# Performance work log

Hardware: AMD Instinct MI355X
Metric: run time of the kernel (lower is better)

The kernel has to match this reference:

```python
import jax, jax.numpy as jnp
from jax import lax
import numpy as np

D_MODEL = 1024
BATCH = 8
SEQ = 2048
DEPTH = 1

CONV_DIM = D_MODEL // 2
CONV_WIDTH = 3
N_HEADS = 8
HEAD_DIM = 64
N_KV_GROUPS = 2
HEADS_PER_GROUP = N_HEADS // N_KV_GROUPS
NSA_DIM = N_HEADS * HEAD_DIM
KV_DIM = N_KV_GROUPS * HEAD_DIM
ROPE_DIM = HEAD_DIM // 4
ROPE_THETA = 500000.0
CMP_BLOCK = 32
CMP_STRIDE = 16
CMP_HIDDEN = 2 * HEAD_DIM
SEL_BLOCK = 64
N_SEL = 16
WINDOW = 512
Q_BLOCK = 128
SEL_Q_CHUNK = 64
N_NSA_BRANCHES = 3
D_FF = 4 * D_MODEL
ALPHA = (2 * DEPTH) ** 0.25
BETA = (8 * DEPTH) ** -0.25
LN_EPS = 1e-5
NEG = -1e30
FORCE = 1e9

IN_SPLITS = (CONV_DIM, CONV_DIM, CONV_DIM, NSA_DIM,
             KV_DIM, KV_DIM, KV_DIM, KV_DIM, KV_DIM, KV_DIM,
             N_HEADS * N_NSA_BRANCHES, D_MODEL, D_MODEL)
N_IN = sum(IN_SPLITS)


def layer_norm(x, g, b):
    xf = x.astype(jnp.float32)
    mu = xf.mean(-1, keepdims=True)
    var = jnp.square(xf - mu).mean(-1, keepdims=True)
    y = (xf - mu) * lax.rsqrt(var + LN_EPS)
    return (y * g.astype(jnp.float32) + b.astype(jnp.float32)).astype(x.dtype)


def masked_softmax(s, mask):
    s = jnp.where(mask, s.astype(jnp.float32), NEG)
    m = s.max(-1, keepdims=True)
    e = jnp.where(mask, jnp.exp(s - m), 0.0)
    return e / jnp.maximum(e.sum(-1, keepdims=True), 1e-30)


def rope_tables(seq):
    inv = ROPE_THETA ** (-jnp.arange(0, ROPE_DIM, 2, dtype=jnp.float32) / ROPE_DIM)
    ang = jnp.arange(seq, dtype=jnp.float32)[:, None] * inv[None, :]
    return jnp.cos(ang), jnp.sin(ang)


def partial_rope(x, cos, sin):
    half = ROPE_DIM // 2
    shape = (cos.shape[0],) + (1,) * (x.ndim - 3) + (half,)
    c = cos.reshape(shape).astype(x.dtype)
    s = sin.reshape(shape).astype(x.dtype)
    x1, x2, rest = x[..., :half], x[..., half:ROPE_DIM], x[..., ROPE_DIM:]
    return jnp.concatenate([x1 * c - x2 * s, x2 * c + x1 * s, rest], axis=-1)


def short_conv_mixer(h, b_gate, c_gate, conv_w):
    u = c_gate * h
    y = lax.conv_general_dilated(u, conv_w, window_strides=(1,),
                                 padding=[(CONV_WIDTH - 1, 0)],
                                 dimension_numbers=('NWC', 'WIO', 'NWC'),
                                 feature_group_count=CONV_DIM)
    return b_gate * y


def compress(kv, pe, w1, w2):
    nc = (kv.shape[1] - CMP_BLOCK) // CMP_STRIDE + 1
    idx = jnp.arange(nc)[:, None] * CMP_STRIDE + jnp.arange(CMP_BLOCK)[None, :]
    blocks = kv[:, idx] + pe[:, None, :].astype(kv.dtype)
    hid = jax.nn.gelu(jnp.einsum('bnlgd,ldh->bngh', blocks, w1))
    return jnp.einsum('bngh,hd->bngd', hid, w2)


def cmp_to_sel_matrix(nc, ns):
    start = np.arange(nc)[:, None] * CMP_STRIDE
    s0 = np.arange(ns)[None, :] * SEL_BLOCK
    return jnp.asarray(((start < s0 + SEL_BLOCK) & (start + CMP_BLOCK > s0)).astype(np.float32))


def nsa_attention(q, k_cmp, v_cmp, k_sel, v_sel, k_win, v_win, gate_logits,
                  pe_k, wk1, wk2, pe_v, wv1, wv2, cos, sin):
    B, S = q.shape[0], q.shape[1]
    G, Z, Dh = N_KV_GROUPS, HEADS_PER_GROUP, HEAD_DIM
    scale = Dh ** -0.5
    t = jnp.arange(S)
    q = q.reshape(B, S, G, Z, Dh)
    k_cmp, v_cmp, k_sel, v_sel, k_win, v_win = [
        a.reshape(B, S, G, Dh) for a in (k_cmp, v_cmp, k_sel, v_sel, k_win, v_win)]
    q_rot = partial_rope(q, cos, sin)
    k_sel = partial_rope(k_sel, cos, sin)
    k_win = partial_rope(k_win, cos, sin)

    kc = compress(k_cmp, pe_k, wk1, wk2)
    vc = compress(v_cmp, pe_v, wv1, wv2)
    nc = kc.shape[1]
    s_c = jnp.einsum('bsgzd,bngd->bgzsn', q, kc) * scale
    blk_end = jnp.arange(nc) * CMP_STRIDE + CMP_BLOCK - 1
    p_c = masked_softmax(s_c, blk_end[None, :] <= t[:, None])
    o_cmp = jnp.einsum('bgzsn,bngd->bsgzd', p_c, vc)

    ns = S // SEL_BLOCK
    n_sel = min(N_SEL, ns)
    imp = jnp.einsum('bgzsn,nj->bgsj', p_c, cmp_to_sel_matrix(nc, ns))
    jblk = jnp.arange(ns)[None, :]
    cur = (t // SEL_BLOCK)[:, None]
    forced = (jblk == 0) | (jblk == cur) | (jblk == cur - 1)
    imp = jnp.where(jblk <= cur, jnp.where(forced, FORCE, imp), NEG)
    vals, sel_idx = lax.top_k(imp, n_sel)
    sel_ok = vals > 0.5 * NEG

    kb = k_sel.reshape(B, ns, SEL_BLOCK, G, Dh).transpose(0, 3, 1, 2, 4)
    vb = v_sel.reshape(B, ns, SEL_BLOCK, G, Dh).transpose(0, 3, 1, 2, 4)
    nq = S // SEL_Q_CHUNK
    gather = jax.vmap(jax.vmap(lambda a, i: a[i]))

    def sel_chunk(args):
        qc, ic, okc, tc = args
        kg = gather(kb, ic)
        vg = gather(vb, ic)
        s = jnp.einsum('bcgzd,bgcnld->bgzcnl', qc, kg) * scale
        kpos = ic[..., None] * SEL_BLOCK + jnp.arange(SEL_BLOCK)
        mask = okc[..., None] & (kpos <= tc[:, None, None])
        nk = n_sel * SEL_BLOCK
        p = masked_softmax(s.reshape(B, G, Z, SEL_Q_CHUNK, nk),
                           mask.reshape(B, G, 1, SEL_Q_CHUNK, nk))
        return jnp.einsum('bgzck,bgckd->bcgzd', p, vg.reshape(B, G, SEL_Q_CHUNK, nk, Dh))

    o_sel = lax.map(sel_chunk, (
        q_rot.reshape(B, nq, SEL_Q_CHUNK, G, Z, Dh).transpose(1, 0, 2, 3, 4, 5),
        sel_idx.reshape(B, G, nq, SEL_Q_CHUNK, n_sel).transpose(2, 0, 1, 3, 4),
        sel_ok.reshape(B, G, nq, SEL_Q_CHUNK, n_sel).transpose(2, 0, 1, 3, 4),
        t.reshape(nq, SEL_Q_CHUNK)))
    o_sel = o_sel.transpose(1, 0, 2, 3, 4, 5).reshape(B, S, G, Z, Dh)

    nqb = S // Q_BLOCK
    nb = WINDOW // Q_BLOCK + 1

    def band(a):
        ap = jnp.pad(a, ((0, 0), (WINDOW, 0), (0, 0), (0, 0)))
        ab = ap.reshape(B, (S + WINDOW) // Q_BLOCK, Q_BLOCK, G, Dh)
        return jnp.concatenate([ab[:, j:j + nqb] for j in range(nb)], axis=2)

    kw = band(k_win)
    vw = band(v_win)
    qw = q_rot.reshape(B, nqb, Q_BLOCK, G, Z, Dh)
    s_w = jnp.einsum('biqgzd,bikgd->bgziqk', qw, kw) * scale
    qpos = t.reshape(nqb, Q_BLOCK)
    kpos = jnp.arange(nqb)[:, None] * Q_BLOCK - WINDOW + jnp.arange(nb * Q_BLOCK)[None, :]
    diff = qpos[:, :, None] - kpos[:, None, :]
    wmask = (kpos[:, None, :] >= 0) & (diff >= 0) & (diff < WINDOW)
    p_w = masked_softmax(s_w, wmask)
    o_win = jnp.einsum('bgziqk,bikgd->biqgzd', p_w, vw).reshape(B, S, G, Z, Dh)

    g = jax.nn.sigmoid(gate_logits.astype(jnp.float32)).reshape(B, S, G, Z, N_NSA_BRANCHES)
    o = g[..., 0:1] * o_cmp + g[..., 1:2] * o_sel + g[..., 2:3] * o_win
    return o.reshape(B, S, NSA_DIM).astype(q.dtype)


def hybrid_layer(x, w_in, conv_w, w_conv_out, pe_k_cmp, w_k_cmp1, w_k_cmp2,
                 pe_v_cmp, w_v_cmp1, w_v_cmp2, w_nsa_out, w_o, ln1_g, ln1_b,
                 w_up, w_down, ln2_g, ln2_b, cos, sin):
    proj = x @ w_in
    offs = np.cumsum(IN_SPLITS)[:-1].tolist()
    (h, b_gate, c_gate, q, k_cmp, v_cmp, k_sel, v_sel, k_win, v_win,
     nsa_gates, g_conv, g_nsa) = jnp.split(proj, offs, axis=-1)
    y_conv = short_conv_mixer(h, b_gate, c_gate, conv_w) @ w_conv_out
    y_nsa = nsa_attention(q, k_cmp, v_cmp, k_sel, v_sel, k_win, v_win, nsa_gates,
                          pe_k_cmp, w_k_cmp1, w_k_cmp2, pe_v_cmp, w_v_cmp1, w_v_cmp2,
                          cos, sin) @ w_nsa_out
    mixed = jax.nn.sigmoid(g_conv) * y_conv + jax.nn.sigmoid(g_nsa) * y_nsa
    x = layer_norm(ALPHA * x + mixed @ w_o, ln1_g, ln1_b)
    ff = jnp.square(jax.nn.relu(x @ w_up)) @ w_down
    return layer_norm(ALPHA * x + ff, ln2_g, ln2_b)


def setup_inputs(seed: int = 0) -> dict:
    key = jax.random.key(seed)
    ks = jax.random.split(key, 20)
    nrm = lambda k, shape, s: jax.random.normal(k, shape, jnp.float32) * s
    L = DEPTH
    return {
        "x": nrm(ks[0], (BATCH, SEQ, D_MODEL), 1.0),
        "w_in": nrm(ks[1], (L, D_MODEL, N_IN), D_MODEL ** -0.5),
        "conv_w": nrm(ks[2], (L, CONV_WIDTH, 1, CONV_DIM), CONV_WIDTH ** -0.5),
        "w_conv_out": nrm(ks[3], (L, CONV_DIM, D_MODEL), CONV_DIM ** -0.5),
        "pe_k_cmp": nrm(ks[4], (L, CMP_BLOCK, HEAD_DIM), 0.5),
        "w_k_cmp1": nrm(ks[5], (L, CMP_BLOCK, HEAD_DIM, CMP_HIDDEN), (CMP_BLOCK * HEAD_DIM) ** -0.5),
        "w_k_cmp2": nrm(ks[6], (L, CMP_HIDDEN, HEAD_DIM), CMP_HIDDEN ** -0.5),
        "pe_v_cmp": nrm(ks[7], (L, CMP_BLOCK, HEAD_DIM), 0.5),
        "w_v_cmp1": nrm(ks[8], (L, CMP_BLOCK, HEAD_DIM, CMP_HIDDEN), (CMP_BLOCK * HEAD_DIM) ** -0.5),
        "w_v_cmp2": nrm(ks[9], (L, CMP_HIDDEN, HEAD_DIM), CMP_HIDDEN ** -0.5),
        "w_nsa_out": nrm(ks[10], (L, NSA_DIM, D_MODEL), NSA_DIM ** -0.5),
        "w_o": nrm(ks[11], (L, D_MODEL, D_MODEL), BETA * D_MODEL ** -0.5),
        "ln1_g": 1.0 + nrm(ks[12], (L, D_MODEL), 0.02),
        "ln1_b": nrm(ks[13], (L, D_MODEL), 0.02),
        "w_up": nrm(ks[14], (L, D_MODEL, D_FF), D_MODEL ** -0.5),
        "w_down": nrm(ks[15], (L, D_FF, D_MODEL), BETA * D_FF ** -0.5),
        "ln2_g": 1.0 + nrm(ks[16], (L, D_MODEL), 0.02),
        "ln2_b": nrm(ks[17], (L, D_MODEL), 0.02),
    }


def reference(x, w_in, conv_w, w_conv_out, pe_k_cmp, w_k_cmp1, w_k_cmp2,
              pe_v_cmp, w_v_cmp1, w_v_cmp2, w_nsa_out, w_o, ln1_g, ln1_b,
              w_up, w_down, ln2_g, ln2_b):
    cos, sin = rope_tables(x.shape[1])
    for l in range(DEPTH):
        x = hybrid_layer(x, w_in[l], conv_w[l], w_conv_out[l], pe_k_cmp[l], w_k_cmp1[l],
                         w_k_cmp2[l], pe_v_cmp[l], w_v_cmp1[l], w_v_cmp2[l], w_nsa_out[l],
                         w_o[l], ln1_g[l], ln1_b[l], w_up[l], w_down[l], ln2_g[l], ln2_b[l],
                         cos, sin)
    return x
```

## Files before the change

### kernel.hip

```cpp
#include <hip/hip_runtime.h>
#include <hip/hip_cooperative_groups.h>
#include <cstdio>
#include <cstdint>
namespace cg = cooperative_groups;
namespace pg8 {
#define PG8_LAS __attribute__((address_space(3)))
typedef unsigned short bf16_t;
typedef short bf16x8 __attribute__((ext_vector_type(8)));
typedef float f32x4 __attribute__((ext_vector_type(4)));
typedef unsigned u32x4 __attribute__((ext_vector_type(4)));
constexpr int BM = 256, BK = 64, HALF = 128, HTB = HALF * BK * 2  , STAGE_BYTES = 8 * HTB, NXCD = 8, WGM = 8;

__host__ __device__ __forceinline__ int lds_byte(int r, int c) { const int st = (r >> 4) * 2 + (c >> 5), rr = r & 15, cc = c & 31, ob = rr * 64 + cc * 2; return st * 1024 + (ob ^ (((ob >> 9) & 1) << 5)); }
__host__ __device__ __forceinline__ void stage_rc(int b, int& R, int& C) { const int st = b / 1024, sb = b % 1024, swz = sb ^ (((sb >> 9) & 1) << 5); R = (st >> 1) * 16 + swz / 64; C = (st & 1) * 32 + (swz % 64) / 2; }
__host__ __device__ __forceinline__ int perm32(int rho) { const int n = rho >> 4, i = rho & 15; return 8 * (i >> 2) + 4 * n + (i & 3); }

struct Unit { int pm, pn; };
struct Gemm { const bf16_t* A; const bf16_t* Bt; int M, N, K; };

struct StaticOrder {
    int nM, nN, nwg, G, c;
    __host__ __device__ void init(int M, int N, int G_, int c_) { nM = M / BM; nN = N / BM; nwg = nM * nN; G = G_; c = c_; }
    __host__ __device__ bool next(int i, Unit& u) const {
        const long L = (long)i * G + c; if (L >= nwg) return false;
        int wgid = (int)L; { const int q = nwg / NXCD, r = nwg % NXCD, xcd = wgid % NXCD, off = wgid / NXCD; wgid = (xcd < r ? xcd * (q + 1) : r * (q + 1) + (xcd - r) * q) + off; }
        const int nig = WGM * nN, gid = wgid / nig, fm = gid * WGM, gsz = (nM - fm) < WGM ? (nM - fm) : WGM;
        u.pm = fm + ((wgid % nig) % gsz); u.pn = (wgid % nig) / gsz; return true;
    }
    __device__ __forceinline__ void a_ready(const Unit&) const {}
    __device__ __forceinline__ void done(const Unit&) const {}
};

__device__ __forceinline__ unsigned cvt_pk_bf16(float lo, float hi) { unsigned r; asm volatile("v_cvt_pk_bf16_f32 %0, %1, %2" : "=v"(r) : "v"(lo), "v"(hi)); return r; }
typedef float f32x2 __attribute__((ext_vector_type(2)));
template <class Epi, class Sched, bool ALIGN_EPI = false, bool SP2 = false>
__device__ __forceinline__ void gemm_phase(PG8_LAS unsigned char* lds, const Gemm g, const Sched& S, const Epi& E) {
    const int tid = threadIdx.x, wid = __builtin_amdgcn_readfirstlane(tid >> 6), lane = tid & 63, wr = wid >> 2, wc = wid & 3, fr = lane & 15, fq = lane >> 4;
    const int K = g.K, nt = K / BK;
    unsigned voffA[2], voffB[2];
#pragma unroll
    for (int i = 0; i < 2; ++i) { int R, C; stage_rc(tid * 16 + i * 8192, R, C); const int Rb = Epi::PERM ? ((R & ~31) + perm32(R & 31)) : R;
        voffA[i] = (unsigned)(R * K + C) * 2u; voffB[i] = (unsigned)(Rb * K + C) * 2u; }
    const size_t kstep = (size_t)(BK * 2);
    const size_t hstep = (size_t)HALF * K * 2;
    const size_t tstep = 2 * hstep;
    const unsigned ldsw = (unsigned)wid * 1024u;
    const int aoff = lds_byte(wr * 64 + fr, fq * 8), boff = lds_byte(wc * 32 + fr, fq * 8);
#define PG8_SA(b, h) (((b) * 2 + (h)) * HTB)
#define PG8_SB(b, h) ((4 + (b) * 2 + (h)) * HTB)
#define PG8_STAGE(bufoff, gbase, voff) do { _Pragma("unroll") for (int _i = 0; _i < 2; ++_i) \
        __builtin_amdgcn_global_load_lds((const unsigned*)((const char*)(gbase) + (voff)[_i]), (PG8_LAS unsigned*)(lds + (bufoff) + ldsw + _i * 8192), 16, 0, 0); } while (0)
#define PG8_LDA(dst, b, h) do { _Pragma("unroll") for (int m = 0; m < 4; ++m) _Pragma("unroll") for (int k = 0; k < 2; ++k) dst[m][k] = *(const PG8_LAS bf16x8*)(lds + PG8_SA(b, h) + aoff + m * 2048 + k * 1024); } while (0)
#define PG8_LDB(dst, b, h) do { _Pragma("unroll") for (int n = 0; n < 2; ++n) _Pragma("unroll") for (int k = 0; k < 2; ++k) dst[n][k] = *(const PG8_LAS bf16x8*)(lds + PG8_SB(b, h) + boff + n * 2048 + k * 1024); } while (0)
#define PG8_MMA(ai, bj, At, Bt) do { __builtin_amdgcn_s_setprio(1); _Pragma("unroll") for (int m = 0; m < 4; ++m) _Pragma("unroll") for (int n = 0; n < 2; ++n) _Pragma("unroll") for (int k = 0; k < 2; ++k) \
        acc[ai][bj][m][n] = __builtin_amdgcn_mfma_f32_16x16x32_bf16(Bt[n][k], At[m][k], acc[ai][bj][m][n], 0, 0, 0); __builtin_amdgcn_s_setprio(0); } while (0)
#define PG8_WAIT_V(n) asm volatile("s_waitcnt vmcnt(" #n ")" ::: "memory")
#define PG8_WAIT_L(n) asm volatile("s_waitcnt lgkmcnt(" #n ")" ::: "memory")
#define PG8_BAR __builtin_amdgcn_s_barrier()
#define PG8_SCHED __builtin_amdgcn_sched_barrier(0)
    Unit cur, nxt; int ui = 0;
    if (!S.next(0, cur)) return;
    f32x4 acc[2][2][4][2];
#pragma unroll
    for (int a = 0; a < 2; ++a)
#pragma unroll
        for (int b = 0; b < 2; ++b)
#pragma unroll
            for (int m = 0; m < 4; ++m)
#pragma unroll
                for (int n = 0; n < 2; ++n) acc[a][b][m][n] = (f32x4){0.f, 0.f, 0.f, 0.f};
    bf16x8 At[4][2], B0[2][2], B1[2][2];
    const char* cA = (const char*)g.A + (size_t)cur.pm * tstep; const char* cB = (const char*)g.Bt + (size_t)cur.pn * tstep;
    S.a_ready(cur);
    if constexpr (SP2) {
        PG8_STAGE(PG8_SB(0, 0), cB, voffB); PG8_STAGE(PG8_SB(0, 1), cB + hstep, voffB); PG8_STAGE(PG8_SA(0, 0), cA, voffA); PG8_STAGE(PG8_SA(0, 1), cA + hstep, voffA);
        if (wr == 1) PG8_BAR;
        PG8_WAIT_V(2); PG8_BAR;
        PG8_STAGE(PG8_SB(1, 0), cB + kstep, voffB); PG8_STAGE(PG8_SA(1, 0), cA + kstep, voffA); PG8_STAGE(PG8_SB(1, 1), cB + hstep + kstep, voffB);
        PG8_WAIT_V(6); PG8_BAR;
    } else {
        PG8_STAGE(PG8_SB(0, 0), cB, voffB); PG8_STAGE(PG8_SA(0, 0), cA, voffA); PG8_STAGE(PG8_SB(0, 1), cB + hstep, voffB); PG8_STAGE(PG8_SA(0, 1), cA + hstep, voffA);
        if (wr == 1) PG8_BAR;
        PG8_WAIT_V(4); PG8_BAR;
        PG8_STAGE(PG8_SB(1, 0), cB + kstep, voffB); PG8_STAGE(PG8_SA(1, 0), cA + kstep, voffA); PG8_STAGE(PG8_SB(1, 1), cB + hstep + kstep, voffB);
        PG8_WAIT_V(6); PG8_BAR;
    }
    for (;;) {
        const bool has_next = S.next(ui + 1, nxt);
        const char* nA = has_next ? (const char*)g.A + (size_t)nxt.pm * tstep : cA; const char* nB = has_next ? (const char*)g.Bt + (size_t)nxt.pn * tstep : cB;
        for (int t = 0; t < nt; t += 2) {
            const bool last = (t == nt - 2);
            const char* a1 = cA + (size_t)(t + 1) * kstep;
            const char* a2 = last ? nA : cA + (size_t)(t + 2) * kstep; const char* b2 = last ? nB : cB + (size_t)(t + 2) * kstep;
            const char* a3 = a2 + kstep; const char* b3 = b2 + kstep;
            if (last && has_next) S.a_ready(nxt);
            if constexpr (SP2) {
            PG8_LDB(B0, 0, 0); PG8_LDB(B1, 0, 1); PG8_SCHED; PG8_LDA(At, 0, 0); PG8_STAGE(PG8_SA(1, 1), a1 + hstep, voffA);
            PG8_WAIT_V(8); PG8_WAIT_L(0); PG8_BAR; PG8_MMA(0, 0, At, B0); PG8_MMA(0, 1, At, B1); PG8_BAR; PG8_SCHED;
            PG8_LDA(At, 0, 1); PG8_STAGE(PG8_SB(0, 0), b2, voffB); PG8_STAGE(PG8_SB(0, 1), b2 + hstep, voffB); PG8_STAGE(PG8_SA(0, 0), a2, voffA);
            PG8_WAIT_V(8); PG8_WAIT_L(0); PG8_BAR; PG8_MMA(1, 0, At, B0); PG8_MMA(1, 1, At, B1); PG8_BAR; PG8_SCHED;
            PG8_LDB(B0, 1, 0); PG8_LDB(B1, 1, 1); PG8_SCHED; PG8_LDA(At, 1, 0); PG8_STAGE(PG8_SA(0, 1), a2 + hstep, voffA);
            PG8_WAIT_V(8); PG8_WAIT_L(0); PG8_BAR; PG8_MMA(0, 0, At, B0); PG8_MMA(0, 1, At, B1); PG8_BAR; PG8_SCHED;
            PG8_LDA(At, 1, 1); PG8_STAGE(PG8_SB(1, 0), b3, voffB); PG8_STAGE(PG8_SB(1, 1), b3 + hstep, voffB); PG8_STAGE(PG8_SA(1, 0), a3, voffA);
            PG8_WAIT_V(8); PG8_WAIT_L(0); PG8_BAR; PG8_MMA(1, 0, At, B0); PG8_MMA(1, 1, At, B1); PG8_BAR; PG8_SCHED;
            } else {
            PG8_LDB(B0, 0, 0); PG8_SCHED; PG8_LDA(At, 0, 0); PG8_STAGE(PG8_SA(1, 1), a1 + hstep, voffA);
            PG8_WAIT_L(8); PG8_BAR; PG8_WAIT_L(0); PG8_MMA(0, 0, At, B0); PG8_BAR; PG8_SCHED;
            PG8_LDB(B1, 0, 1); PG8_STAGE(PG8_SB(0, 0), b2, voffB);
            PG8_BAR; PG8_WAIT_L(0); PG8_MMA(0, 1, At, B1); PG8_BAR;
            PG8_LDA(At, 0, 1); PG8_STAGE(PG8_SA(0, 0), a2, voffA);
            PG8_BAR; PG8_WAIT_L(0); PG8_MMA(1, 0, At, B0); PG8_BAR; PG8_SCHED;
            PG8_STAGE(PG8_SB(0, 1), b2 + hstep, voffB);
            PG8_WAIT_V(6); PG8_BAR; PG8_MMA(1, 1, At, B1); PG8_BAR;
            PG8_LDB(B0, 1, 0); PG8_SCHED; PG8_LDA(At, 1, 0); PG8_STAGE(PG8_SA(0, 1), a2 + hstep, voffA);
            PG8_WAIT_L(8); PG8_BAR; PG8_WAIT_L(0); PG8_MMA(0, 0, At, B0); PG8_BAR; PG8_SCHED;
            PG8_LDB(B1, 1, 1); PG8_STAGE(PG8_SB(1, 0), b3, voffB);
            PG8_BAR; PG8_WAIT_L(0); PG8_MMA(0, 1, At, B1); PG8_BAR;
            PG8_LDA(At, 1, 1); PG8_STAGE(PG8_SA(1, 0), a3, voffA);
            PG8_BAR; PG8_WAIT_L(0); PG8_MMA(1, 0, At, B0); PG8_BAR; PG8_SCHED;
            PG8_STAGE(PG8_SB(1, 1), b3 + hstep, voffB);
            PG8_WAIT_V(6); PG8_BAR; PG8_MMA(1, 1, At, B1); PG8_BAR;
            }
        }
        if constexpr (ALIGN_EPI) { if (wr == 0) PG8_BAR; }
        if constexpr (!Epi::AFTER_DRAIN) { E(acc, cur, wr, wc, fr, fq); S.done(cur); }
        if (!has_next) break;
#pragma unroll
        for (int a = 0; a < 2; ++a)
#pragma unroll
            for (int b = 0; b < 2; ++b)
#pragma unroll
                for (int m = 0; m < 4; ++m)
#pragma unroll
                    for (int n = 0; n < 2; ++n) acc[a][b][m][n] = (f32x4){0.f, 0.f, 0.f, 0.f};
        cur = nxt; cA = nA; cB = nB; ++ui;
        if constexpr (ALIGN_EPI) { if (wr == 1) PG8_BAR; }
    }
    PG8_WAIT_V(0);
    if constexpr (!ALIGN_EPI) { if (wr == 0) PG8_BAR; }
    PG8_BAR;
    if constexpr (Epi::AFTER_DRAIN) { E.fused(acc, cur, wr, wc, fr, fq, lds, wid, lane); S.done(cur); }
#undef PG8_SA
#undef PG8_SB
#undef PG8_STAGE
#undef PG8_LDA
#undef PG8_LDB
#undef PG8_MMA
#undef PG8_WAIT_V
#undef PG8_WAIT_L
#undef PG8_BAR
#undef PG8_SCHED
}
}

#define LAS __attribute__((address_space(3)))
typedef unsigned short bf16;
typedef unsigned u32x4 __attribute__((ext_vector_type(4)));
typedef unsigned u32x2 __attribute__((ext_vector_type(2)));
typedef float f32x4 __attribute__((ext_vector_type(4)));
typedef float f32x16 __attribute__((ext_vector_type(16)));
typedef short bf16x8 __attribute__((ext_vector_type(8)));
typedef short s16x4 __attribute__((ext_vector_type(4)));

constexpr int M = 16384, DM = 1024, SEQ = 2048, FF = 4096, NINP = 5120, NIN = 4888;
constexpr float ALPHA = 1.189207115002721f;
constexpr float LN_EPS = 1e-5f;
constexpr int LDS_BYTES = 147456;
constexpr size_t MiB = 1u << 20;
constexpr size_t WS_ROPE = 0, WS_CBIAS = 256 * 1024;
constexpr size_t WS_W1T = 1 * MiB, WS_W2T = 2 * MiB, WS_KC = 2 * MiB + 512 * 1024, WS_VC = WS_KC + 256 * 1024;
constexpr size_t WS_WIN = 4 * MiB, WS_WCONV = 14 * MiB, WS_WNSA = 15 * MiB, WS_WO = 16 * MiB, WS_WUP = 18 * MiB, WS_WDOWN = 26 * MiB;
constexpr size_t WS_XB = 34 * MiB;
constexpr size_t WS_HBC = 66 * MiB;
constexpr size_t WS_O = 66 * MiB;
constexpr size_t WS_T1 = 82 * MiB;
constexpr size_t WS_Q = 114 * MiB, WS_QR = 130 * MiB, WS_KV = 146 * MiB, WS_GT = 170 * MiB, WS_GC = 172 * MiB, WS_GN = 204 * MiB, WS_MIX1 = 236 * MiB;
constexpr size_t WS_HB = 66 * MiB;

struct Params {
    const float *x, *w_in, *conv_w, *w_conv_out, *pe_k, *w_k1, *w_k2, *pe_v, *w_v1, *w_v2, *w_nsa_out, *w_o, *ln1_g, *ln1_b, *w_up, *w_down, *ln2_g, *ln2_b;
    float* out; unsigned char* ws;
};

__device__ __forceinline__ unsigned f2bf(float f) { unsigned u = __builtin_bit_cast(unsigned, f); return (u + 0x7fffu + ((u >> 16) & 1u)) >> 16; }
__device__ __forceinline__ unsigned pk2(float lo, float hi) { return pg8::cvt_pk_bf16(lo, hi); }
__device__ __forceinline__ float bflo(unsigned w) { return __builtin_bit_cast(float, w << 16); }
__device__ __forceinline__ float bfhi(unsigned w) { return __builtin_bit_cast(float, w & 0xffff0000u); }
__device__ __forceinline__ float sigm(float v) { return 1.f / (1.f + __expf(-v)); }
__device__ __forceinline__ float wave_sum(float v) {
#pragma unroll
    for (int o = 1; o < 64; o <<= 1) v += __shfl_xor(v, o);
    return v;
}
#define LDS_WAIT() asm volatile("s_waitcnt lgkmcnt(0)" ::: "memory")

namespace pg8 {
struct EpiProj {
    static constexpr bool PERM = true, AFTER_DRAIN = false;
    bf16_t *HBC, *Q, *QR, *KV, *GC, *GN; float* GT; const float* rope;
    __device__ __forceinline__ void operator()(const f32x4 (&acc)[2][2][4][2], const Unit& u, int wr, int wc, int fr, int fq) const {
        const int pn = u.pn; const int row0 = u.pm * BM + wr * 64 + fr; const int cl = wc * 32 + 8 * fq;
        const bool ropew = ((wc & 1) == 0);
#pragma unroll
        for (int ai = 0; ai < 2; ++ai)
#pragma unroll
            for (int m = 0; m < 4; ++m) {
                const int row = row0 + ai * HALF + m * 16;
#pragma unroll
                for (int bj = 0; bj < 2; ++bj) {
                    f32x4 v0 = acc[ai][bj][m][0], v1 = acc[ai][bj][m][1];
                    const int ct = bj * HALF + cl;
                    if (pn < 6) {
                        u32x4 w; w.x = cvt_pk_bf16(v0[0], v0[1]); w.y = cvt_pk_bf16(v0[2], v0[3]); w.z = cvt_pk_bf16(v1[0], v1[1]); w.w = cvt_pk_bf16(v1[2], v1[3]);
                        *(u32x4*)(HBC + (size_t)row * 1536 + pn * 256 + ct) = w;
                    } else if (pn < 11) {
                        const bool isq = pn < 8;
                        if (isq) { u32x4 w; w.x = cvt_pk_bf16(v0[0], v0[1]); w.y = cvt_pk_bf16(v0[2], v0[3]); w.z = cvt_pk_bf16(v1[0], v1[1]); w.w = cvt_pk_bf16(v1[2], v1[3]);
                            *(u32x4*)(Q + (size_t)row * 512 + (pn - 6) * 256 + ct) = w; }
                        const bool dorope = ropew && (isq || (pn >= 9 && bj == 0));
                        if (dorope) {
                            const float* rp = rope + (size_t)(row & (SEQ - 1)) * 16;
                            const f32x4 c0 = *(const f32x4*)(rp), c1 = *(const f32x4*)(rp + 4), s0 = *(const f32x4*)(rp + 8), s1 = *(const f32x4*)(rp + 12);
                            f32x4 o0, o1;
#pragma unroll
                            for (int e = 0; e < 4; ++e) { o0[e] = __shfl_xor(v0[e], 16); o1[e] = __shfl_xor(v1[e], 16); }
                            if (fq == 0) { v0 = v0 * c0 - o0 * s0; v1 = v1 * c1 - o1 * s1; }
                            else if (fq == 1) { v0 = v0 * c0 + o0 * s0; v1 = v1 * c1 + o1 * s1; }
                        }
                        u32x4 w; w.x = cvt_pk_bf16(v0[0], v0[1]); w.y = cvt_pk_bf16(v0[2], v0[3]); w.z = cvt_pk_bf16(v1[0], v1[1]); w.w = cvt_pk_bf16(v1[2], v1[3]);
                        if (isq) *(u32x4*)(QR + (size_t)row * 512 + (pn - 6) * 256 + ct) = w;
                        else *(u32x4*)(KV + (size_t)row * 768 + (pn - 8) * 256 + ct) = w;
                    } else if (pn < 19) {
#pragma unroll
                        for (int e = 0; e < 4; ++e) { v0[e] = sigm(v0[e]); v1[e] = sigm(v1[e]); }
                        u32x4 w; w.x = cvt_pk_bf16(v0[0], v0[1]); w.y = cvt_pk_bf16(v0[2], v0[3]); w.z = cvt_pk_bf16(v1[0], v1[1]); w.w = cvt_pk_bf16(v1[2], v1[3]);
                        bf16_t* dst = (pn < 15) ? GC + (size_t)row * 1024 + (pn - 11) * 256 + ct : GN + (size_t)row * 1024 + (pn - 15) * 256 + ct;
                        *(u32x4*)dst = w;
                    } else {
                        if (bj == 0 && wc == 0) {
#pragma unroll
                            for (int e = 0; e < 4; ++e) { v0[e] = sigm(v0[e]); v1[e] = sigm(v1[e]); }
                            *(f32x4*)(GT + (size_t)row * 32 + cl) = v0; *(f32x4*)(GT + (size_t)row * 32 + cl + 4) = v1;
                        }
                    }
                }
            }
    }
};
struct EpiGate1 {
    static constexpr bool PERM = true, AFTER_DRAIN = false;
    const bf16_t* G; float* T1;
    __device__ __forceinline__ void operator()(const f32x4 (&acc)[2][2][4][2], const Unit& u, int wr, int wc, int fr, int fq) const {
        const int row0 = u.pm * BM + wr * 64 + fr; const int col0 = u.pn * BM + wc * 32 + 8 * fq;
#pragma unroll
        for (int ai = 0; ai < 2; ++ai)
#pragma unroll
            for (int m = 0; m < 4; ++m) { const size_t off = (size_t)(row0 + ai * HALF + m * 16) * 1024 + col0;
#pragma unroll
                for (int bj = 0; bj < 2; ++bj) { const u32x4 g = *(const u32x4*)(G + off + bj * HALF); const f32x4 v0 = acc[ai][bj][m][0], v1 = acc[ai][bj][m][1];
                    f32x4 o0, o1; o0[0] = v0[0] * bflo(g.x); o0[1] = v0[1] * bfhi(g.x); o0[2] = v0[2] * bflo(g.y); o0[3] = v0[3] * bfhi(g.y);
                    o1[0] = v1[0] * bflo(g.z); o1[1] = v1[1] * bfhi(g.z); o1[2] = v1[2] * bflo(g.w); o1[3] = v1[3] * bfhi(g.w);
                    *(f32x4*)(T1 + off + bj * HALF) = o0; *(f32x4*)(T1 + off + bj * HALF + 4) = o1; } }
    }
};
struct EpiGate2 {
    static constexpr bool PERM = true, AFTER_DRAIN = false;
    const bf16_t* G; const float* T1; bf16_t* O;
    __device__ __forceinline__ void operator()(const f32x4 (&acc)[2][2][4][2], const Unit& u, int wr, int wc, int fr, int fq) const {
        const int row0 = u.pm * BM + wr * 64 + fr; const int col0 = u.pn * BM + wc * 32 + 8 * fq;
#pragma unroll
        for (int ai = 0; ai < 2; ++ai)
#pragma unroll
            for (int m = 0; m < 4; ++m) { const size_t off = (size_t)(row0 + ai * HALF + m * 16) * 1024 + col0;
#pragma unroll
                for (int bj = 0; bj < 2; ++bj) { const u32x4 g = *(const u32x4*)(G + off + bj * HALF); const f32x4 v0 = acc[ai][bj][m][0], v1 = acc[ai][bj][m][1];
                    const f32x4 t0 = *(const f32x4*)(T1 + off + bj * HALF), t1 = *(const f32x4*)(T1 + off + bj * HALF + 4);
                    f32x4 o0, o1; o0[0] = t0[0] + v0[0] * bflo(g.x); o0[1] = t0[1] + v0[1] * bfhi(g.x); o0[2] = t0[2] + v0[2] * bflo(g.y); o0[3] = t0[3] + v0[3] * bfhi(g.y);
                    o1[0] = t1[0] + v1[0] * bflo(g.z); o1[1] = t1[1] + v1[1] * bfhi(g.z); o1[2] = t1[2] + v1[2] * bflo(g.w); o1[3] = t1[3] + v1[3] * bfhi(g.w);
                    u32x4 w; w.x = cvt_pk_bf16(o0[0], o0[1]); w.y = cvt_pk_bf16(o0[2], o0[3]); w.z = cvt_pk_bf16(o1[0], o1[1]); w.w = cvt_pk_bf16(o1[2], o1[3]);
                    *(u32x4*)(O + off + bj * HALF) = w; } }
    }
};
struct EpiRes {
    static constexpr bool PERM = false, AFTER_DRAIN = false;
    const float* base; float* out;
    __device__ __forceinline__ void operator()(const f32x4 (&acc)[2][2][4][2], const Unit& u, int wr, int wc, int fr, int fq) const {
        const int row0 = u.pm * BM + wr * 64 + fr; const int col0 = u.pn * BM + wc * 32 + 4 * fq;
#pragma unroll
        for (int ai = 0; ai < 2; ++ai)
#pragma unroll
            for (int m = 0; m < 4; ++m) { const size_t off = (size_t)(row0 + ai * HALF + m * 16) * 1024 + col0;
#pragma unroll
                for (int bj = 0; bj < 2; ++bj)
#pragma unroll
                    for (int n = 0; n < 2; ++n) { const f32x4 b = *(const f32x4*)(base + off + bj * HALF + n * 16); *(f32x4*)(out + off + bj * HALF + n * 16) = b * ALPHA + acc[ai][bj][m][n]; } }
    }
};
struct EpiUp {
    static constexpr bool PERM = true, AFTER_DRAIN = false;
    bf16_t* O;
    __device__ __forceinline__ void operator()(const f32x4 (&acc)[2][2][4][2], const Unit& u, int wr, int wc, int fr, int fq) const {
        const int row0 = u.pm * BM + wr * 64 + fr; const int col0 = u.pn * BM + wc * 32 + 8 * fq;
#pragma unroll
        for (int ai = 0; ai < 2; ++ai)
#pragma unroll
            for (int m = 0; m < 4; ++m) { const size_t off = (size_t)(row0 + ai * HALF + m * 16) * FF + col0;
#pragma unroll
                for (int bj = 0; bj < 2; ++bj) { f32x4 v0 = acc[ai][bj][m][0], v1 = acc[ai][bj][m][1];
#pragma unroll
                    for (int e = 0; e < 4; ++e) { const float a = fmaxf(v0[e], 0.f), b = fmaxf(v1[e], 0.f); v0[e] = a * a; v1[e] = b * b; }
                    u32x4 w; w.x = cvt_pk_bf16(v0[0], v0[1]); w.y = cvt_pk_bf16(v0[2], v0[3]); w.z = cvt_pk_bf16(v1[0], v1[1]); w.w = cvt_pk_bf16(v1[2], v1[3]);
                    *(u32x4*)(O + off + bj * HALF) = w; } }
    }
};
}

template <int MODE>
__device__ __forceinline__ void p0_transpose_item(const float* W, int K, int N, int Nd, bf16* WT, LAS float* scr, int item, int lane) {
    const int nblk = Nd / 32, kb = item / nblk, nb = item % nblk, k0 = 64 * kb, n0 = 32 * nb;
    int sc = n0 + (lane & 31); bool ok = true;
    if (MODE == 1) { const int nd = sc; if (nd < 2816) sc = nd; else if (nd < 4864) sc = nd + 24; else if (nd < 4888) sc = nd - 4864 + 2816; else ok = false; }
#pragma unroll 8
    for (int i = 0; i < 32; ++i) { const int kk = 2 * i + (lane >> 5); scr[kk * 33 + (lane & 31)] = ok ? W[(size_t)(k0 + kk) * N + sc] : 0.f; }
    LDS_WAIT();
    const int c = lane & 7;
#pragma unroll
    for (int j = 0; j < 4; ++j) { const int n = (lane >> 3) + 8 * j; const LAS float* s = scr + (8 * c) * 33 + n;
        u32x4 o; o.x = pk2(s[0 * 33], s[1 * 33]); o.y = pk2(s[2 * 33], s[3 * 33]); o.z = pk2(s[4 * 33], s[5 * 33]); o.w = pk2(s[6 * 33], s[7 * 33]);
        *(u32x4*)(WT + (size_t)(n0 + n) * K + k0 + 8 * c) = o; }
// ... 171 lines not shown
            mx = fmaxf(mx, __shfl_xor(mx, 32));
            float l = 0.f;
#pragma unroll
            for (int sub = 0; sub < 4; ++sub)
#pragma unroll
                for (int r = 0; r < 16; ++r) { const float e = __builtin_amdgcn_exp2f(s[sub][r] - mx); s[sub][r] = e; l += e; }
            l += __shfl_xor(l, 32);
            const float linv = 1.f / fmaxf(l, 1e-30f);
#pragma unroll
            for (int sub = 0; sub < 4; ++sub)
#pragma unroll
                for (int r = 0; r < 16; ++r) s[sub][r] *= linv;
            LAS float* iw = impW + (z * 64 + 32 * qh + r32) * 32;
            float prev = 0.f;
#pragma unroll
            for (int i = 0; i < 16; ++i) { const int sub = i >> 2, qd = i & 3;
                const float rv = __shfl_xor(s[sub][4 * qd + 3], 32);
                const float gs = (s[sub][4 * qd] + s[sub][4 * qd + 1]) + (s[sub][4 * qd + 2] + s[sub][4 * qd + 3]);
                iw[8 * sub + 2 * qd + hi] = gs + (hi ? rv : prev); prev = rv; }
#pragma unroll
            for (int sub = 0; sub < 4; ++sub) { pc[sub][0] = packp(s[sub], 0); pc[sub][1] = packp(s[sub], 1); }
        }
        __syncthreads();
        {
            const int q = tid >> 3, part = tid & 7;
            unsigned bits = 0u;
            if (qt >= 16) {
                float v[32];
#pragma unroll
                for (int j = 0; j < 32; ++j) { const LAS float* a = impW + q * 32 + j; v[j] = ((a[0] + a[2048]) + a[4096]) + a[6144]; }
#pragma unroll
                for (int jj = 0; jj < 4; ++jj) { const int j = part * 4 + jj;
                    if (j >= 1 && j <= qt - 2) { const LAS float* a = impW + q * 32 + j; const float vj = ((a[0] + a[2048]) + a[4096]) + a[6144]; int rank = 0;
#pragma unroll
                        for (int i = 1; i < 32; ++i) { const bool cand = (i <= qt - 2); rank += (cand && (v[i] > vj || (v[i] == vj && i < j))) ? 1 : 0; }
                        if (rank < 13) bits |= 1u << j; } }
                bits |= __shfl_xor(bits, 1); bits |= __shfl_xor(bits, 2); bits |= __shfl_xor(bits, 4);
                bits |= 1u | (1u << qt) | (1u << (qt - 1));
            } else bits = (2u << qt) - 1u;
            if (part == 0) selm[q] = bits;
        }
        __syncthreads();
        const unsigned mysel = selm[32 * qh + r32];
        const float g0 = GT[tok * 32 + head * 3 + 0], g1 = GT[tok * 32 + head * 3 + 1], g2 = GT[tok * 32 + head * 3 + 2];
        f32x16 o[2];
        {
#pragma unroll
            for (int r = 0; r < 16; ++r) { o[0][r] = 0.f; o[1][r] = 0.f; }
#pragma unroll
            for (int sub = 0; sub < 4; ++sub) pv_sub(o, pc[sub][0], pc[sub][1], lds + L_VC + (sub >> 1) * 8192, sub & 1, vb);
            if (hi == 0) fac[r32] = g0;
            LDS_WAIT();
#pragma unroll
            for (int r = 0; r < 16; ++r) { const float f = facl[cr(r)]; totL[r * 64] = o[0][r] * f; totL[(16 + r) * 64] = o[1][r] * f; }
            LDS_WAIT();
        }
        bf16x8 qr[4];
#pragma unroll
        for (int ks = 0; ks < 4; ++ks) qr[ks] = *(const bf16x8*)(QRb + tok * 512 + head * 64 + ks * 16 + hi * 8);
        const int nsel = qt + 1, nwin = (qt < 8 ? qt : 8) + 1, ntile = nsel + nwin;
        const bf16* kvb = KV + (size_t)(b * SEQ) * 768 + g * 64;
        u32x4 kreg, vreg;
        {
            kreg = *(const u32x4*)(kvb + (size_t)lane * 768 + 256 + wid * 8); vreg = *(const u32x4*)(kvb + (size_t)vkey * 768 + 384 + vd);
            *(LAS u32x4*)(lds + L_K + tid * 16) = kreg; *(LAS u32x4*)(lds + L_V + tid * 16) = vreg;
        }
        __syncthreads();
        float mrun = -1e30f, lrun = 0.f;
#pragma unroll
        for (int r = 0; r < 16; ++r) { o[0][r] = 0.f; o[1][r] = 0.f; }
        for (int i = 0; i < ntile; ++i) {
            const int buf = i & 1; const bool iswin = i >= nsel; const int kt = iswin ? qt - (nwin - 1) + (i - nsel) : i;
            if (i + 1 < ntile) { const int i1 = i + 1; const bool w1 = i1 >= nsel; const int kt1 = w1 ? qt - (nwin - 1) + (i1 - nsel) : i1; const int co = w1 ? 512 : 256;
                kreg = *(const u32x4*)(kvb + (size_t)(kt1 * 64 + lane) * 768 + co + wid * 8); vreg = *(const u32x4*)(kvb + (size_t)(kt1 * 64 + vkey) * 768 + co + 128 + vd); }
            if (i == nsel) {
                float lt = lrun + __shfl_xor(lrun, 32);
                if (hi == 0) fac[r32] = g1 / fmaxf(lt, 1e-30f);
                LDS_WAIT();
#pragma unroll
                for (int r = 0; r < 16; ++r) { const float f = facl[cr(r)]; totL[r * 64] += o[0][r] * f; totL[(16 + r) * 64] += o[1][r] * f; o[0][r] = 0.f; o[1][r] = 0.f; }
                mrun = -1e30f; lrun = 0.f;
                LDS_WAIT();
            }
            const LAS unsigned char* kb = lds + L_K + buf * 8192 + hi * 1024 + r32 * 16;
            f32x16 p0, p1;
#pragma unroll
            for (int r = 0; r < 16; ++r) { p0[r] = 0.f; p1[r] = 0.f; }
#pragma unroll
            for (int ks = 0; ks < 4; ++ks) { const bf16x8 a0 = *(const LAS bf16x8*)(kb + ks * 2048), a1 = *(const LAS bf16x8*)(kb + ks * 2048 + 512);
                p0 = __builtin_amdgcn_mfma_f32_32x32x16_bf16(a0, qr[ks], p0, 0, 0, 0); p1 = __builtin_amdgcn_mfma_f32_32x32x16_bf16(a1, qr[ks], p1, 0, 0, 0); }
            const bool blk_ok = iswin ? true : ((mysel >> kt) & 1u) != 0u;
            float mx = -INFINITY;
            const bool edge = (kt == qt) || (iswin && kt == qt - 8);
            if (edge) { const int d0 = qpos - kt * 64 - 4 * hi;
#pragma unroll
                for (int r = 0; r < 16; ++r) {
                    const bool ok0 = blk_ok && (cr(r) <= d0) && (!iswin || cr(r) + 512 > d0), ok1 = blk_ok && (cr(r) + 32 <= d0) && (!iswin || cr(r) + 544 > d0);
                    p0[r] = ok0 ? p0[r] * SC : -INFINITY; p1[r] = ok1 ? p1[r] * SC : -INFINITY; mx = fmaxf(mx, fmaxf(p0[r], p1[r])); }
            } else {
#pragma unroll
                for (int r = 0; r < 16; ++r) { p0[r] = blk_ok ? p0[r] * SC : -INFINITY; p1[r] = blk_ok ? p1[r] * SC : -INFINITY; mx = fmaxf(mx, fmaxf(p0[r], p1[r])); }
            }
            mx = fmaxf(mx, __shfl_xor(mx, 32));
            const float mnew = fmaxf(mrun, mx), alpha = __builtin_amdgcn_exp2f(mrun - mnew); mrun = mnew;
            float ls = 0.f;
#pragma unroll
            for (int r = 0; r < 16; ++r) { p0[r] = __builtin_amdgcn_exp2f(p0[r] - mnew); p1[r] = __builtin_amdgcn_exp2f(p1[r] - mnew); ls += p0[r] + p1[r]; }
            lrun = lrun * alpha + ls;
            if (__any(alpha != 1.f)) {
                if (hi == 0) fac[r32] = alpha;
                LDS_WAIT();
#pragma unroll
                for (int r = 0; r < 16; ++r) { const float f = facl[cr(r)]; o[0][r] *= f; o[1][r] *= f; }
                LDS_WAIT();
            }
            const LAS unsigned char* vt = lds + L_V + buf * 8192;
            pv_sub(o, packp(p0, 0), packp(p0, 1), vt, 0, vb); pv_sub(o, packp(p1, 0), packp(p1, 1), vt, 1, vb);
            if (i + 1 < ntile) { *(LAS u32x4*)(lds + L_K + (buf ^ 1) * 8192 + tid * 16) = kreg; *(LAS u32x4*)(lds + L_V + (buf ^ 1) * 8192 + tid * 16) = vreg; }
            __syncthreads();
        }
        {
            float lt = lrun + __shfl_xor(lrun, 32);
            if (hi == 0) fac[r32] = g2 / fmaxf(lt, 1e-30f);
            LDS_WAIT();
            bf16* orow = Ob + ((size_t)b * SEQ + q0 + 32 * qh + 4 * hi) * 512 + head * 64 + r32;
#pragma unroll
            for (int r = 0; r < 16; ++r) { const float f = facl[cr(r)]; const float t0 = totL[r * 64] + o[0][r] * f, t1 = totL[(16 + r) * 64] + o[1][r] * f;
                orow[cr(r) * 512] = (bf16)f2bf(t0); orow[cr(r) * 512 + 32] = (bf16)f2bf(t1); }
        }
        __syncthreads();
    }
}
}

__device__ __forceinline__ void ln_phase(float* X, const float* gam, const float* bet, bf16* XB) {
    const int lane = threadIdx.x & 63, wave = threadIdx.x >> 6; const int gw = blockIdx.x * 8 + wave, NGW = gridDim.x * 8;
    f32x4 gv[4], bv[4];
#pragma unroll
    for (int j = 0; j < 4; ++j) { gv[j] = ((const f32x4*)gam)[lane + 64 * j]; bv[j] = ((const f32x4*)bet)[lane + 64 * j]; }
    for (int m = gw; m < M; m += NGW) {
        f32x4* xr = (f32x4*)(X + (size_t)m * DM) + lane; f32x4 v[4]; float s = 0.f;
#pragma unroll
        for (int j = 0; j < 4; ++j) { v[j] = xr[64 * j]; s += (v[j][0] + v[j][1]) + (v[j][2] + v[j][3]); }
        const float mean = wave_sum(s) * (1.f / DM); float s2 = 0.f;
#pragma unroll
        for (int j = 0; j < 4; ++j) { v[j] = v[j] - mean; s2 += (v[j][0] * v[j][0] + v[j][1] * v[j][1]) + (v[j][2] * v[j][2] + v[j][3] * v[j][3]); }
        const float rstd = 1.f / sqrtf(wave_sum(s2) * (1.f / DM) + LN_EPS);
#pragma unroll
        for (int j = 0; j < 4; ++j) { const f32x4 y = v[j] * rstd * gv[j] + bv[j]; xr[64 * j] = y;
            if (XB) { u32x2 w; w.x = pk2(y[0], y[1]); w.y = pk2(y[2], y[3]); ((u32x2*)(XB + (size_t)m * DM))[lane + 64 * j] = w; } }
    }
}

__global__ void __launch_bounds__(512, 2) mega(Params p) {
    extern __shared__ __attribute__((aligned(16))) unsigned char lds_raw[];
    LAS unsigned char* lds = (LAS unsigned char*)lds_raw;
    cg::grid_group grid = cg::this_grid();
    unsigned char* ws = p.ws;
    const int G = gridDim.x, c = blockIdx.x;
#ifndef PH_MASK
#define PH_MASK 0xffff
#endif
    if (PH_MASK & 1) p0_prologue(p, lds);
    grid.sync();
    if (PH_MASK & 2) {
        pg8::Gemm g{(const bf16*)(ws + WS_XB), (const bf16*)(ws + WS_WIN), M, NINP, DM}; pg8::StaticOrder S; S.init(M, NINP, G, c);
        pg8::EpiProj E{(bf16*)(ws + WS_HBC), (bf16*)(ws + WS_Q), (bf16*)(ws + WS_QR), (bf16*)(ws + WS_KV), (bf16*)(ws + WS_GC), (bf16*)(ws + WS_GN), (float*)(ws + WS_GT), (const float*)(ws + WS_ROPE)};
        pg8::gemm_phase<pg8::EpiProj, pg8::StaticOrder, true, true>(lds, g, S, E);
    }
    grid.sync();
    if (PH_MASK & 4) p2_compress(p, lds);
    if (PH_MASK & 8) p2_conv(p);
    grid.sync();
    if (PH_MASK & 16) att::attn_phase(p, lds);
    grid.sync();
    if (PH_MASK & 32) {
        pg8::Gemm g{(const bf16*)(ws + WS_MIX1), (const bf16*)(ws + WS_WCONV), M, DM, 512}; pg8::StaticOrder S; S.init(M, DM, G, c);
        pg8::EpiGate1 E{(const bf16*)(ws + WS_GC), (float*)(ws + WS_T1)};
        pg8::gemm_phase<pg8::EpiGate1, pg8::StaticOrder, true, true>(lds, g, S, E);
    }
    if (PH_MASK & 64) {
        pg8::Gemm g{(const bf16*)(ws + WS_O), (const bf16*)(ws + WS_WNSA), M, DM, 512}; pg8::StaticOrder S; S.init(M, DM, G, c);
        pg8::EpiGate2 E{(const bf16*)(ws + WS_GN), (const float*)(ws + WS_T1), (bf16*)(ws + WS_XB)};
        pg8::gemm_phase<pg8::EpiGate2, pg8::StaticOrder, true, true>(lds, g, S, E);
    }
    grid.sync();
    if (PH_MASK & 128) {
        pg8::Gemm g{(const bf16*)(ws + WS_XB), (const bf16*)(ws + WS_WO), M, DM, DM}; pg8::StaticOrder S; S.init(M, DM, G, c);
        pg8::EpiRes E{p.x, p.out};
        pg8::gemm_phase<pg8::EpiRes, pg8::StaticOrder, true, true>(lds, g, S, E);
    }
    grid.sync();
    if (PH_MASK & 256) ln_phase(p.out, p.ln1_g, p.ln1_b, (bf16*)(ws + WS_XB));
    grid.sync();
    if (PH_MASK & 512) {
        pg8::Gemm g{(const bf16*)(ws + WS_XB), (const bf16*)(ws + WS_WUP), M, FF, DM}; pg8::StaticOrder S; S.init(M, FF, G, c);
        pg8::EpiUp E{(bf16*)(ws + WS_HB)};
        pg8::gemm_phase<pg8::EpiUp, pg8::StaticOrder, true, true>(lds, g, S, E);
    }
    grid.sync();
    if (PH_MASK & 1024) {
        pg8::Gemm g{(const bf16*)(ws + WS_HB), (const bf16*)(ws + WS_WDOWN), M, DM, FF}; pg8::StaticOrder S; S.init(M, DM, G, c);
        pg8::EpiRes E{p.out, p.out};
        pg8::gemm_phase<pg8::EpiRes, pg8::StaticOrder, true, true>(lds, g, S, E);
    }
    grid.sync();
    if (PH_MASK & 2048) ln_phase(p.out, p.ln2_g, p.ln2_b, nullptr);
}

extern "C" void kernel_launch(void* const* d_in, const int* in_sizes, int n_in, void* d_out, int out_size,
                              void* d_ws, size_t ws_size, hipStream_t stream) {
    static int grid = 0;
    if (!grid) {
        int dev = 0, cus = 0, per_cu = 0;
        (void)hipGetDevice(&dev);
        (void)hipDeviceGetAttribute(&cus, hipDeviceAttributeMultiprocessorCount, dev);
        (void)hipFuncSetAttribute((const void*)mega, hipFuncAttributeMaxDynamicSharedMemorySize, LDS_BYTES);
        (void)hipOccupancyMaxActiveBlocksPerMultiprocessor(&per_cu, (const void*)mega, 512, LDS_BYTES);
        (void)hipGetLastError();
        grid = cus > 0 ? cus : 256;
        if (ws_size < 252 * MiB) fprintf(stderr, "kernel_launch: workspace too small (%zu)\n", ws_size);
    }
    Params p{};
    const float** f = (const float**)&p;
    for (int i = 0; i < 18; ++i) f[i] = (const float*)d_in[i];
    p.out = (float*)d_out; p.ws = (unsigned char*)d_ws;
    void* args[] = {&p};
    hipError_t e = hipLaunchCooperativeKernel((void*)mega, dim3(grid), dim3(512), args, LDS_BYTES, stream);
    if (e != hipSuccess) fprintf(stderr, "cooperative launch failed: %s (grid %d)\n", hipGetErrorString(e), grid);
}
```

Before: 1.119 ms.

## Replace cooperative grid.sync with hierarchical per-XCD atomic barrier

Most grid-wide cg grid.sync calls are replaced by a custom two-level barrier. Workgroups first arrive on a per-XCD counter, then one representative per XCD arrives on a top-level counter, with generation counters and a spin timeout. The aim is to cut the latency of the many phase barriers in the persistent megakernel by keeping most atomic traffic local to each XCD. In exchange it adds a hipMemsetAsync per launch to reset the control block, and correctness depends on hand-placed fences and a timeout escape that could silently break synchronization. Probe hooks for duplicating phases are also added, and the PH_MASK phase switches are removed.

Result: faster. 909.0 us (-18.8%).

```diff
diff --git a/kernel.hip b/kernel.hip
--- a/kernel.hip
+++ b/kernel.hip
@@ -175,6 +175,8 @@
 constexpr size_t WS_O = 66 * MiB;
 constexpr size_t WS_T1 = 82 * MiB;
 constexpr size_t WS_Q = 114 * MiB, WS_QR = 130 * MiB, WS_KV = 146 * MiB, WS_GT = 170 * MiB, WS_GC = 172 * MiB, WS_GN = 204 * MiB, WS_MIX1 = 236 * MiB;
+constexpr size_t WS_CTL = 3 * MiB, CTL_BYTES = 65536;
+constexpr int LDS_BARST = 147392;
 constexpr size_t WS_HB = 66 * MiB;
 
 struct Params {
@@ -652,60 +654,135 @@
     }
 }
 
+#define XB_TMO      128
+#define XB_XCNT(j)  (256  + 64 * (j))
+#define XB_XSUB(j)  (1280 + 64 * (j))
+#define XB_XGEN(j)  (2304 + 64 * (j))
+#define XB_TOP      3328
+#define XB_TOPGEN   3392
+#define XCD_BAR_WORDS 3456
+#define XB_SPIN_CAP (1u << 18)
+
+__device__ __forceinline__ unsigned xb_ld(unsigned* p)              { return __hip_atomic_load(p, __ATOMIC_RELAXED, __HIP_MEMORY_SCOPE_AGENT); }
+__device__ __forceinline__ unsigned xb_add(unsigned* p, unsigned v) { return __hip_atomic_fetch_add(p, v, __ATOMIC_RELAXED, __HIP_MEMORY_SCOPE_AGENT); }
+__device__ __forceinline__ unsigned xb_xcc_id() { return (unsigned)__builtin_amdgcn_s_getreg((3 << 11) | 20) & 0xFu; }
+#define XB_SPIN(cond, bar) do { unsigned _sp = 0; while (cond) { __builtin_amdgcn_s_sleep(1); \
+    if ((++_sp & 255u) == 0u) { if (xb_ld(&(bar)[XB_TMO])) break; if (_sp > XB_SPIN_CAP) { atomicAdd(&(bar)[XB_TMO], 1u); break; } } } } while (0)
+
+struct XcdBarrier {
+    unsigned* bar; unsigned x;
+    volatile LAS unsigned* st;
+};
+
+__device__ __forceinline__ XcdBarrier xcd_barrier_post(unsigned* bar, volatile LAS unsigned* st) {
+    XcdBarrier b; b.bar = bar; b.x = xb_xcc_id(); b.st = st;
+    if (threadIdx.x == 0) (void)xb_add(&bar[XB_XCNT(b.x)], 1u);
+    return b;
+}
+__device__ __forceinline__ void xcd_barrier_complete(unsigned* bar, unsigned x, unsigned& nloc, unsigned& nx) {
+    const unsigned G = gridDim.x * gridDim.y * gridDim.z;
+    unsigned sum, cnt, mine, sp = 0u;
+    for (;;) {
+        sum = 0u; cnt = 0u; mine = 0u;
+#pragma unroll
+        for (unsigned j = 0; j < 16; ++j) { const unsigned c = xb_ld(&bar[XB_XCNT(j)]); sum += c; cnt += (c > 0u) ? 1u : 0u; mine = (j == x) ? c : mine; }
+        if (sum == G) break;
+        __builtin_amdgcn_s_sleep(1);
+        if ((++sp & 255u) == 0u) { if (xb_ld(&bar[XB_TMO])) break; if (sp > XB_SPIN_CAP) { atomicAdd(&bar[XB_TMO], 1u); break; } }
+    }
+    nloc = mine > 0u ? mine : 1u; nx = cnt > 0u ? cnt : 1u;
+}
+
+__device__ __forceinline__ void xcd_barrier(const XcdBarrier& b) {
+    asm volatile("s_waitcnt vmcnt(0)" ::: "memory");
+    __syncthreads();
+    if (threadIdx.x == 0) {
+        unsigned* bar = b.bar;
+        __builtin_amdgcn_s_waitcnt(0);
+        unsigned nloc = b.st[0], nx = b.st[1];
+        if (nloc == 0u) { xcd_barrier_complete(bar, b.x, nloc, nx); b.st[0] = nloc; b.st[1] = nx; }
+        const unsigned old = xb_add(&bar[XB_XSUB(b.x)], 1u);
+        const unsigned gen = old / nloc;
+        if (old + 1u == (gen + 1u) * nloc) {
+            __builtin_amdgcn_fence(__ATOMIC_RELEASE, "agent");
+            asm volatile("s_waitcnt vmcnt(0)" ::: "memory");
+            const unsigned og = xb_add(&bar[XB_TOP], 1u);
+            const unsigned tg = og / nx;
+            if (og + 1u == (tg + 1u) * nx) xb_add(&bar[XB_TOPGEN], 1u);
+            else XB_SPIN(xb_ld(&bar[XB_TOPGEN]) == tg, bar);
+            __builtin_amdgcn_fence(__ATOMIC_ACQUIRE, "agent");
+            xb_add(&bar[XB_XGEN(b.x)], 1u);
+            asm volatile("s_waitcnt vmcnt(0)" ::: "memory");
+        } else {
+            XB_SPIN(xb_ld(&bar[XB_XGEN(b.x)]) == gen, bar);
+            __builtin_amdgcn_fence(__ATOMIC_ACQUIRE, "agent");
+            asm volatile("s_waitcnt vmcnt(0)" ::: "memory");
+        }
+    }
+    __syncthreads();
+}
+
+#ifndef PROBE_DUP
+#define PROBE_DUP -1
+#endif
+#define RUN_P1() do { pg8::Gemm g{(const bf16*)(ws + WS_XB), (const bf16*)(ws + WS_WIN), M, NINP, DM}; pg8::StaticOrder S; S.init(M, NINP, G, c); \
+        pg8::EpiProj E{(bf16*)(ws + WS_HBC), (bf16*)(ws + WS_Q), (bf16*)(ws + WS_QR), (bf16*)(ws + WS_KV), (bf16*)(ws + WS_GC), (bf16*)(ws + WS_GN), (float*)(ws + WS_GT), (const float*)(ws + WS_ROPE)}; \
+        pg8::gemm_phase<pg8::EpiProj, pg8::StaticOrder, true, true>(lds, g, S, E); } while (0)
+#define RUN_P5() do { { pg8::Gemm g{(const bf16*)(ws + WS_MIX1), (const bf16*)(ws + WS_WCONV), M, DM, 512}; pg8::StaticOrder S; S.init(M, DM, G, c); \
+        pg8::EpiGate1 E{(const bf16*)(ws + WS_GC), (float*)(ws + WS_T1)}; \
+        pg8::gemm_phase<pg8::EpiGate1, pg8::StaticOrder, true, true>(lds, g, S, E); } \
+      { pg8::Gemm g{(const bf16*)(ws + WS_O), (const bf16*)(ws + WS_WNSA), M, DM, 512}; pg8::StaticOrder S; S.init(M, DM, G, c); \
+        pg8::EpiGate2 E{(const bf16*)(ws + WS_GN), (const float*)(ws + WS_T1), (bf16*)(ws + WS_XB)}; \
+        pg8::gemm_phase<pg8::EpiGate2, pg8::StaticOrder, true, true>(lds, g, S, E); } } while (0)
+#define RUN_P6() do { pg8::Gemm g{(const bf16*)(ws + WS_XB), (const bf16*)(ws + WS_WO), M, DM, DM}; pg8::StaticOrder S; S.init(M, DM, G, c); \
+        pg8::EpiRes E{p.x, p.out}; \
+        pg8::gemm_phase<pg8::EpiRes, pg8::StaticOrder, true, true>(lds, g, S, E); } while (0)
+#define RUN_P8() do { pg8::Gemm g{(const bf16*)(ws + WS_XB), (const bf16*)(ws + WS_WUP), M, FF, DM}; pg8::StaticOrder S; S.init(M, FF, G, c); \
+        pg8::EpiUp E{(bf16*)(ws + WS_HB)}; \
+        pg8::gemm_phase<pg8::EpiUp, pg8::StaticOrder, true, true>(lds, g, S, E); } while (0)
+#define RUN_P9() do { pg8::Gemm g{(const bf16*)(ws + WS_HB), (const bf16*)(ws + WS_WDOWN), M, DM, FF}; pg8::StaticOrder S; S.init(M, DM, G, c); \
+        pg8::EpiRes E{p.out, p.out}; \
+        pg8::gemm_phase<pg8::EpiRes, pg8::StaticOrder, true, true>(lds, g, S, E); } while (0)
+
 __global__ void __launch_bounds__(512, 2) mega(Params p) {
     extern __shared__ __attribute__((aligned(16))) unsigned char lds_raw[];
     LAS unsigned char* lds = (LAS unsigned char*)lds_raw;
     cg::grid_group grid = cg::this_grid();
     unsigned char* ws = p.ws;
     const int G = gridDim.x, c = blockIdx.x;
-#ifndef PH_MASK
-#define PH_MASK 0xffff
+    if (threadIdx.x < 2) ((LAS unsigned*)(lds + LDS_BARST))[threadIdx.x] = 0u;
+    __syncthreads();
+    const XcdBarrier xbar = xcd_barrier_post((unsigned*)(ws + WS_CTL), (volatile LAS unsigned*)(lds + LDS_BARST));
+#define GSYNC() xcd_barrier(xbar)
+    p0_prologue(p, lds);
+    if (PROBE_DUP == 0) { grid.sync(); p0_prologue(p, lds); }
+    grid.sync();
+    RUN_P1();
+    if (PROBE_DUP == 1) RUN_P1();
+    GSYNC();
+    p2_compress(p, lds); p2_conv(p);
+    if (PROBE_DUP == 2) { GSYNC(); p2_compress(p, lds); p2_conv(p); }
+    GSYNC();
+    att::attn_phase(p, lds);
+    if (PROBE_DUP == 3) { GSYNC(); att::attn_phase(p, lds); }
+    GSYNC();
+    RUN_P5();
+    if (PROBE_DUP == 5) RUN_P5();
+    GSYNC();
+    RUN_P6();
+    if (PROBE_DUP == 6) RUN_P6();
+    GSYNC();
+    ln_phase(p.out, p.ln1_g, p.ln1_b, (bf16*)(ws + WS_XB));
+    GSYNC();
+    RUN_P8();
+    if (PROBE_DUP == 8) RUN_P8();
+    GSYNC();
+    RUN_P9();
+    GSYNC();
+#ifdef PROBE_SYNCS
+    for (int i_ = 0; i_ < PROBE_SYNCS; ++i_) GSYNC();
 #endif
-    if (PH_MASK & 1) p0_prologue(p, lds);
-    grid.sync();
-    if (PH_MASK & 2) {
-        pg8::Gemm g{(const bf16*)(ws + WS_XB), (const bf16*)(ws + WS_WIN), M, NINP, DM}; pg8::StaticOrder S; S.init(M, NINP, G, c);
-        pg8::EpiProj E{(bf16*)(ws + WS_HBC), (bf16*)(ws + WS_Q), (bf16*)(ws + WS_QR), (bf16*)(ws + WS_KV), (bf16*)(ws + WS_GC), (bf16*)(ws + WS_GN), (float*)(ws + WS_GT), (const float*)(ws + WS_ROPE)};
-        pg8::gemm_phase<pg8::EpiProj, pg8::StaticOrder, true, true>(lds, g, S, E);
-    }
-    grid.sync();
-    if (PH_MASK & 4) p2_compress(p, lds);
-    if (PH_MASK & 8) p2_conv(p);
-    grid.sync();
-    if (PH_MASK & 16) att::attn_phase(p, lds);
-    grid.sync();
-    if (PH_MASK & 32) {
-        pg8::Gemm g{(const bf16*)(ws + WS_MIX1), (const bf16*)(ws + WS_WCONV), M, DM, 512}; pg8::StaticOrder S; S.init(M, DM, G, c);
-        pg8::EpiGate1 E{(const bf16*)(ws + WS_GC), (float*)(ws + WS_T1)};
-        pg8::gemm_phase<pg8::EpiGate1, pg8::StaticOrder, true, true>(lds, g, S, E);
-    }
-    if (PH_MASK & 64) {
-        pg8::Gemm g{(const bf16*)(ws + WS_O), (const bf16*)(ws + WS_WNSA), M, DM, 512}; pg8::StaticOrder S; S.init(M, DM, G, c);
-        pg8::EpiGate2 E{(const bf16*)(ws + WS_GN), (const float*)(ws + WS_T1), (bf16*)(ws + WS_XB)};
-        pg8::gemm_phase<pg8::EpiGate2, pg8::StaticOrder, true, true>(lds, g, S, E);
-    }
-    grid.sync();
-    if (PH_MASK & 128) {
-        pg8::Gemm g{(const bf16*)(ws + WS_XB), (const bf16*)(ws + WS_WO), M, DM, DM}; pg8::StaticOrder S; S.init(M, DM, G, c);
-        pg8::EpiRes E{p.x, p.out};
-        pg8::gemm_phase<pg8::EpiRes, pg8::StaticOrder, true, true>(lds, g, S, E);
-    }
-    grid.sync();
-    if (PH_MASK & 256) ln_phase(p.out, p.ln1_g, p.ln1_b, (bf16*)(ws + WS_XB));
-    grid.sync();
-    if (PH_MASK & 512) {
-        pg8::Gemm g{(const bf16*)(ws + WS_XB), (const bf16*)(ws + WS_WUP), M, FF, DM}; pg8::StaticOrder S; S.init(M, FF, G, c);
-        pg8::EpiUp E{(bf16*)(ws + WS_HB)};
-        pg8::gemm_phase<pg8::EpiUp, pg8::StaticOrder, true, true>(lds, g, S, E);
-    }
-    grid.sync();
-    if (PH_MASK & 1024) {
-        pg8::Gemm g{(const bf16*)(ws + WS_HB), (const bf16*)(ws + WS_WDOWN), M, DM, FF}; pg8::StaticOrder S; S.init(M, DM, G, c);
-        pg8::EpiRes E{p.out, p.out};
-        pg8::gemm_phase<pg8::EpiRes, pg8::StaticOrder, true, true>(lds, g, S, E);
-    }
-    grid.sync();
-    if (PH_MASK & 2048) ln_phase(p.out, p.ln2_g, p.ln2_b, nullptr);
+    ln_phase(p.out, p.ln2_g, p.ln2_b, nullptr);
 }
 
 extern "C" void kernel_launch(void* const* d_in, const int* in_sizes, int n_in, void* d_out, int out_size,
@@ -721,6 +798,7 @@
         grid = cus > 0 ? cus : 256;
         if (ws_size < 252 * MiB) fprintf(stderr, "kernel_launch: workspace too small (%zu)\n", ws_size);
     }
+    (void)hipMemsetAsync((unsigned char*)d_ws + WS_CTL, 0, CTL_BYTES, stream);
     Params p{};
     const float** f = (const float**)&p;
     for (int i = 0; i < 18; ++i) f[i] = (const float*)d_in[i];
```
